# Kernel optimization log

Hardware: AMD Instinct MI355X
Metric: run time of the kernel (lower is better)

## Reference

```python
"""Hybrid streaming-encoder block: one DeepNorm post-LN layer with two parallel, gated token mixers.

Inputs:
  x          (BATCH, SEQ, D_MODEL) float32   frame features
  positions  (BATCH, SEQ) int32             absolute frame index (rotary phase of mixer B)
  weights    trunk-entry LayerNorm, per-layer stacked (leading DEPTH axis) parameters
Output:
  (BATCH, SEQ, D_MODEL) float32

Layer: h <- LN(alpha*h + W_out(sig(g_A)*P_A(A(h)*silu(z_A)) + sig(g_B)*P_B(B(h)*silu(z_B))))
  A: chunked attention, each frame sees its own chunk + 8 previous chunks, learned clipped
     relative-position bias per head (streaming Conformer / U2).
  B: multi-head latent attention (low-rank q and kv, decoupled shared rotary key), chunk-causal.
"""
import jax, jax.numpy as jnp
from jax import lax

D_MODEL = 1024
BATCH = 4
SEQ = 8192
DEPTH = 1

CHUNK = 64

A_HEADS = 8
A_HEAD_DIM = 64
A_WIDTH = A_HEADS * A_HEAD_DIM
A_LEFT_CHUNKS = 8
A_BAND = (A_LEFT_CHUNKS + 1) * CHUNK
REL_CLIP = 128

B_HEADS = 8
B_NOPE_DIM = 64
B_ROPE_DIM = 32
B_QK_DIM = B_NOPE_DIM + B_ROPE_DIM
B_V_DIM = 64
B_WIDTH = B_HEADS * B_V_DIM
Q_LORA = 256
KV_LORA = 128
ROPE_THETA = 10000.0
Q_BLOCK = 128

DEEPNORM_ALPHA = (2 * DEPTH) ** 0.25
DEEPNORM_BETA = (8 * DEPTH) ** -0.25
LN_EPS = 1e-5
RMS_EPS = 1e-6
NEG_INF = -1e30

IN_SPLITS = (A_WIDTH, A_WIDTH, A_WIDTH, A_WIDTH,
             Q_LORA, KV_LORA, B_ROPE_DIM, B_WIDTH,
             D_MODEL, D_MODEL)
IN_COLS = sum(IN_SPLITS)


def _split_points():
    pts, acc = [], 0
    for w in IN_SPLITS[:-1]:
        acc += w
        pts.append(acc)
    return pts


def layer_norm(x, g, b):
    xf = x.astype(jnp.float32)
    mu = jnp.mean(xf, axis=-1, keepdims=True)
    var = jnp.mean(jnp.square(xf - mu), axis=-1, keepdims=True)
    return ((xf - mu) * lax.rsqrt(var + LN_EPS) * g.astype(jnp.float32) + b.astype(jnp.float32)).astype(x.dtype)


def rms_norm(x, g):
    xf = x.astype(jnp.float32)
    return (xf * lax.rsqrt(jnp.mean(jnp.square(xf), axis=-1, keepdims=True) + RMS_EPS) * g.astype(jnp.float32)).astype(x.dtype)


def rope(x, positions):
    half = x.shape[-1] // 2
    inv_freq = ROPE_THETA ** (-jnp.arange(half, dtype=jnp.float32) / half)
    ang = positions.astype(jnp.float32)[..., None] * inv_freq
    cos = jnp.cos(ang)[:, :, None, :]
    sin = jnp.sin(ang)[:, :, None, :]
    x1 = x[..., :half].astype(jnp.float32)
    x2 = x[..., half:].astype(jnp.float32)
    return jnp.concatenate([x1 * cos - x2 * sin, x2 * cos + x1 * sin], axis=-1).astype(x.dtype)


def chunked_relpos_attention(q, k, v, rel_bias):
    B, S, H, Dh = q.shape
    n_chunks = S // CHUNK
    pad = A_LEFT_CHUNKS * CHUNK
    k_pad = jnp.pad(k, ((0, 0), (pad, 0), (0, 0), (0, 0)))
    v_pad = jnp.pad(v, ((0, 0), (pad, 0), (0, 0), (0, 0)))
    rel = jnp.clip(jnp.arange(CHUNK)[:, None] + pad - jnp.arange(A_BAND)[None, :], -REL_CLIP, REL_CLIP) + REL_CLIP
    bias = jnp.transpose(rel_bias[rel], (2, 0, 1)).astype(jnp.float32)
    scale = Dh ** -0.5

    def one_chunk(c):
        start = c * CHUNK
        qc = lax.dynamic_slice_in_dim(q, start, CHUNK, axis=1)
        kc = lax.dynamic_slice_in_dim(k_pad, start, A_BAND, axis=1)
        vc = lax.dynamic_slice_in_dim(v_pad, start, A_BAND, axis=1)
        s = jnp.einsum('bqhd,bkhd->bhqk', qc, kc).astype(jnp.float32) * scale + bias
        valid = (start - pad + jnp.arange(A_BAND)) >= 0
        s = jnp.where(valid[None, None, None, :], s, NEG_INF)
        p = jax.nn.softmax(s, axis=-1).astype(vc.dtype)
        return jnp.einsum('bhqk,bkhd->bqhd', p, vc)

    out = lax.map(one_chunk, jnp.arange(n_chunks))
    return jnp.transpose(out, (1, 0, 2, 3, 4)).reshape(B, S, H, Dh)


def chunk_causal_attention(q, k, v):
    B, S, H, Dqk = q.shape
    n_blocks = S // Q_BLOCK
    scale = Dqk ** -0.5
    key_chunk = jnp.arange(S) // CHUNK

    def one_block(i):
        start = i * Q_BLOCK
        qb = lax.dynamic_slice_in_dim(q, start, Q_BLOCK, axis=1)
        s = jnp.einsum('bqhd,bkhd->bhqk', qb, k).astype(jnp.float32) * scale
        q_chunk = (start + jnp.arange(Q_BLOCK)) // CHUNK
        mask = key_chunk[None, :] <= q_chunk[:, None]
        s = jnp.where(mask[None, None], s, NEG_INF)
        p = jax.nn.softmax(s, axis=-1).astype(v.dtype)
        return jnp.einsum('bhqk,bkhd->bqhd', p, v)

    out = lax.map(one_block, jnp.arange(n_blocks))
    return jnp.transpose(out, (1, 0, 2, 3, 4)).reshape(B, S, H, v.shape[-1])


def setup_inputs(seed: int = 0) -> dict:
    key = jax.random.key(seed)
    ks = jax.random.split(key, 16)
    f32 = jnp.float32
    nrm = lambda k, shape, s: jax.random.normal(k, shape, f32) * s
    return {
        "x": jax.random.normal(ks[0], (BATCH, SEQ, D_MODEL), f32),
        "positions": jnp.broadcast_to(jnp.arange(SEQ, dtype=jnp.int32), (BATCH, SEQ)),
        "ln_in_g": 1.0 + nrm(ks[1], (D_MODEL,), 0.01),
        "ln_in_b": nrm(ks[2], (D_MODEL,), 0.01),
        "w_in": nrm(ks[3], (DEPTH, D_MODEL, IN_COLS), D_MODEL ** -0.5),
        "b_in": nrm(ks[4], (DEPTH, IN_COLS), 0.01),
        "q_norm_g": 1.0 + nrm(ks[5], (DEPTH, Q_LORA), 0.01),
        "kv_norm_g": 1.0 + nrm(ks[6], (DEPTH, KV_LORA), 0.01),
        "w_uq": nrm(ks[7], (DEPTH, Q_LORA, B_HEADS * B_QK_DIM), Q_LORA ** -0.5),
        "w_ukv": nrm(ks[8], (DEPTH, KV_LORA, B_HEADS * (B_NOPE_DIM + B_V_DIM)), KV_LORA ** -0.5),
        "rel_bias": nrm(ks[9], (DEPTH, 2 * REL_CLIP + 1, A_HEADS), 0.2),
        "w_proj_a": nrm(ks[10], (DEPTH, A_WIDTH, D_MODEL), A_WIDTH ** -0.5 * DEEPNORM_BETA),
        "w_proj_b": nrm(ks[11], (DEPTH, B_WIDTH, D_MODEL), B_WIDTH ** -0.5 * DEEPNORM_BETA),
        "w_out": nrm(ks[12], (DEPTH, D_MODEL, D_MODEL), D_MODEL ** -0.5 * DEEPNORM_BETA),
        "ln_post_g": 1.0 + nrm(ks[13], (DEPTH, D_MODEL), 0.01),
        "ln_post_b": nrm(ks[14], (DEPTH, D_MODEL), 0.01),
    }


def reference(x, positions, ln_in_g, ln_in_b, w_in, b_in, q_norm_g, kv_norm_g, w_uq, w_ukv,
              rel_bias, w_proj_a, w_proj_b, w_out, ln_post_g, ln_post_b):
    B, S, _ = x.shape
    h = layer_norm(x, ln_in_g, ln_in_b)
    pts = _split_points()
    for l in range(DEPTH):
        proj = h @ w_in[l] + b_in[l]
        a_q, a_k, a_v, a_z, b_cq, b_ckv, b_kr, b_z, g_a, g_b = jnp.split(proj, pts, axis=-1)

        ya = chunked_relpos_attention(a_q.reshape(B, S, A_HEADS, A_HEAD_DIM),
                                      a_k.reshape(B, S, A_HEADS, A_HEAD_DIM),
                                      a_v.reshape(B, S, A_HEADS, A_HEAD_DIM), rel_bias[l])
        ya = (ya.reshape(B, S, A_WIDTH) * jax.nn.silu(a_z)) @ w_proj_a[l]

        cq = rms_norm(b_cq, q_norm_g[l])
        qb = (cq @ w_uq[l]).reshape(B, S, B_HEADS, B_QK_DIM)
        q_full = jnp.concatenate([qb[..., :B_NOPE_DIM], rope(qb[..., B_NOPE_DIM:], positions)], axis=-1)
        ckv = rms_norm(b_ckv, kv_norm_g[l])
        kv = (ckv @ w_ukv[l]).reshape(B, S, B_HEADS, B_NOPE_DIM + B_V_DIM)
        k_pe = rope(b_kr[:, :, None, :], positions)
        k_full = jnp.concatenate([kv[..., :B_NOPE_DIM],
                                  jnp.broadcast_to(k_pe, (B, S, B_HEADS, B_ROPE_DIM))], axis=-1)
        yb = chunk_causal_attention(q_full, k_full, kv[..., B_NOPE_DIM:])
        yb = (yb.reshape(B, S, B_WIDTH) * jax.nn.silu(b_z)) @ w_proj_b[l]

        mixed = jax.nn.sigmoid(g_a) * ya + jax.nn.sigmoid(g_b) * yb
        out = mixed @ w_out[l]
        h = layer_norm(DEEPNORM_ALPHA * h + out, ln_post_g[l], ln_post_b[l])
    return h
```

## Files before the change

### kernel.hip

```cpp
#include <hip/hip_runtime.h>
#include <hip/hip_cooperative_groups.h>
#include <cstdio>
#include <cstdint>
namespace cg = cooperative_groups;

#ifndef ONE_LAUNCH
#define ONE_LAUNCH 1
#endif

#define LAS __attribute__((address_space(3)))
typedef unsigned short bf16_t;
typedef short bf16x8 __attribute__((ext_vector_type(8)));
typedef short s16x4 __attribute__((ext_vector_type(4)));
typedef float f32x2 __attribute__((ext_vector_type(2)));
typedef float f32x4 __attribute__((ext_vector_type(4)));
typedef float f32x16 __attribute__((ext_vector_type(16)));
typedef unsigned u32x2 __attribute__((ext_vector_type(2)));
typedef unsigned u32x4 __attribute__((ext_vector_type(4)));

constexpr int NTOK = 32768, DMOD = 1024, SEQ = 8192;
constexpr int INC = 5024, INCP = 5120;
constexpr int C_AQ = 0, C_AK = 512, C_AV = 1024, C_AZ = 1536, C_CQ = 2048, C_CKV = 2304, C_KR = 2432, C_BZ = 2560, C_GA = 3072, C_GB = 4096;
constexpr float LOG2E = 1.4426950408889634f;
constexpr float C2A = 0.125f * LOG2E;
// ... 6 lines not shown
constexpr size_t WS_STAT = 2 * MiB;
constexpr size_t WS_RS = 2 * MiB + 512 * 1024;
constexpr size_t WS_WUQ = 3 * MiB;
constexpr size_t WS_WUKV = 3 * MiB + 512 * 1024;
constexpr size_t WS_WP = 4 * MiB;
constexpr size_t WS_WOUT = 6 * MiB;
constexpr size_t WS_CS = 8 * MiB;
constexpr size_t WS_WIN = 12 * MiB;
constexpr size_t WS_KPE = 22 * MiB;
constexpr size_t WS_HB = 24 * MiB;
constexpr size_t WS_QB = 24 * MiB;
constexpr size_t WS_KB = 88 * MiB;
constexpr size_t WS_VB = 120 * MiB;
constexpr size_t WS_MIX = 88 * MiB;
constexpr size_t WS_PROJ = 152 * MiB;
constexpr size_t WS_END = 472 * MiB;

__device__ __forceinline__ unsigned cvt_pk_bf16(float lo, float hi) { unsigned r; asm volatile("v_cvt_pk_bf16_f32 %0, %1, %2" : "=v"(r) : "v"(lo), "v"(hi)); return r; }
__device__ __forceinline__ float bf_lo(unsigned w) { return __uint_as_float(w << 16); }
__device__ __forceinline__ float bf_hi(unsigned w) { return __uint_as_float(w & 0xffff0000u); }
__device__ __forceinline__ float bf1(bf16_t b) { return __uint_as_float(((unsigned)b) << 16); }
__device__ __forceinline__ float wave_sum(float v) {
#pragma unroll
    for (int o = 1; o < 64; o <<= 1) v += __shfl_xor(v, o);
    return v;
}
__device__ __forceinline__ float sigmoidf_(float x) { return __builtin_amdgcn_rcpf(1.0f + __builtin_amdgcn_exp2f(-x * LOG2E)); }
#define LDS_WAIT() asm volatile("s_waitcnt lgkmcnt(0)" ::: "memory")

namespace pg8 {
// ... 93 lines not shown
#pragma unroll
            for (int m = 0; m < 4; ++m) { const size_t row = (size_t)(row0 + ai * HALF + m * 16); const bf16_t* rowp = PROJp + row * INCP + col0 + (SECOND ? C_GB : C_GA);
#pragma unroll
                for (int bj = 0; bj < 2; ++bj) { const u32x4 gt = *(const u32x4*)(rowp + bj * HALF); u32x4 pv = (u32x4){0u, 0u, 0u, 0u};
                    if (SECOND) pv = *(const u32x4*)(MIXp + row * DMOD + col0 + bj * HALF);
                    float o[8];
#pragma unroll
                    for (int j = 0; j < 4; ++j) { o[2 * j] = bf_lo(pv[j]) + acc[ai][bj][m][j >> 1][(j & 1) * 2] * bf_lo(gt[j]); o[2 * j + 1] = bf_hi(pv[j]) + acc[ai][bj][m][j >> 1][(j & 1) * 2 + 1] * bf_hi(gt[j]); }
                    u32x4 w; w.x = cvt_pk_bf16(o[0], o[1]); w.y = cvt_pk_bf16(o[2], o[3]); w.z = cvt_pk_bf16(o[4], o[5]); w.w = cvt_pk_bf16(o[6], o[7]);
                    *(u32x4*)(MIXp + row * DMOD + col0 + bj * HALF) = w; }
                asm volatile("" ::: "memory"); }
    }
};
struct EpiOut {
    static constexpr bool PERM = false; static constexpr int MID_T = -1;
    float* Y; const float* X; const float* stat; const float* g; const float* b;
    __device__ __forceinline__ void mid(Acc&, const Unit&, int, int, int, int) const {}
    __device__ __forceinline__ void operator()(const Acc& acc, const Unit& u, int wr, int wc, int fr, int fq) const {
        const int row0 = u.pm * BM + wr * 64 + fr; const int col0 = u.pn * BM + wc * 32 + 4 * fq;
        f32x4 gv[2][2], bv[2][2];
#pragma unroll
        for (int bj = 0; bj < 2; ++bj)
#pragma unroll
            for (int n = 0; n < 2; ++n) { gv[bj][n] = *(const f32x4*)(g + col0 + bj * HALF + n * 16) * ALPHA; bv[bj][n] = *(const f32x4*)(b + col0 + bj * HALF + n * 16) * ALPHA; }
#pragma unroll
        for (int ai = 0; ai < 2; ++ai)
#pragma unroll
            for (int m = 0; m < 4; ++m) { const size_t row = (size_t)(row0 + ai * HALF + m * 16); const f32x2 st = *(const f32x2*)(stat + 2 * row); const size_t off = row * DMOD + col0;
#pragma unroll
                for (int bj = 0; bj < 2; ++bj)
#pragma unroll
                    for (int n = 0; n < 2; ++n) { const f32x4 xv = *(const f32x4*)(X + off + bj * HALF + n * 16);
                        const f32x4 o = ((xv - st.x) * st.y) * gv[bj][n] + bv[bj][n] + acc[ai][bj][m][n];
                        *(f32x4*)(Y + off + bj * HALF + n * 16) = o; }
                asm volatile("" ::: "memory"); }
    }
};

template <class Epi, bool ALIGN_EPI = true, bool SP2 = true>
__device__ __forceinline__ void gemm_phase(LAS unsigned char* lds, const Gemm g, const StaticOrder& S, const Epi& E) {
    const int tid = threadIdx.x, wid = __builtin_amdgcn_readfirstlane(tid >> 6), lane = tid & 63, wr = wid >> 2, wc = wid & 3, fr = lane & 15, fq = lane >> 4;
    const int K = g.K, nt = K / BK;
    unsigned voffA[2], voffB[2];
#pragma unroll
    for (int i = 0; i < 2; ++i) { int R, C; stage_rc(tid * 16 + i * 8192, R, C); const int Rb = Epi::PERM ? ((R & ~31) + perm32(R & 31)) : R;
        voffA[i] = (unsigned)(R * g.lda + C) * 2u; voffB[i] = (unsigned)(Rb * g.ldb + C) * 2u; }
    const size_t kstep = (size_t)(BK * 2);
    const size_t hsA = (size_t)HALF * g.lda * 2, hsB = (size_t)HALF * g.ldb * 2;
    const size_t tsA = 2 * hsA, tsB = 2 * hsB;
// ... 77 lines not shown
#undef PG8_WAIT_L
#undef PG8_BAR
#undef PG8_SCHED
}
}

namespace att {
constexpr int KOFF = 0, KSLOT = 12288, VOFF = 24576, VSLOT = 8192, WSF = 40960, OST = 43008, TAB = 75776, LDS_END = 77824;
constexpr float THR = 8.0f;
__device__ __forceinline__ int crow(int r, int hi) { return (r & 3) + 8 * (r >> 2) + 4 * hi; }
typedef short v4i16_t __attribute__((ext_vector_type(4)));
__device__ __forceinline__ s16x4 vtr(const LAS char* p) { return __builtin_bit_cast(s16x4, __builtin_amdgcn_ds_read_tr16_b64_v4i16((LAS v4i16_t*)p)); }

struct Ptrs { const bf16_t* PROJ; const bf16_t* QB; const bf16_t* KB; const bf16_t* VB; const bf16_t* KPE; bf16_t* YAB; const float* relb; };

template <int MODE>
__device__ __forceinline__ void attn_unit(LAS char* lds, int b, int h, int qb, const Ptrs& P) {
    constexpr int ND0 = MODE ? 6 : 4;
    const int tid = threadIdx.x, lane = tid & 63, r32 = lane & 31, hi = lane >> 5; const int wid = __builtin_amdgcn_readfirstlane(tid >> 6);
    const size_t rowbase = (size_t)b * SEQ; const int q0 = qb * 256;
    const size_t qrow = rowbase + q0 + wid * 32 + r32;
    const bf16_t* Qp = MODE ? (P.QB + qrow * 768 + h * 96) : (P.PROJ + qrow * INCP + C_AQ + h * 64);
    bf16x8 qr[ND0];
#pragma unroll
    for (int d0 = 0; d0 < ND0; ++d0) qr[d0] = *(const bf16x8*)(Qp + d0 * 16 + hi * 8);
    const int cw = 4 * qb + (wid >> 1);
    const int t_first = MODE ? 0 : ((4 * qb - 8) > 0 ? (4 * qb - 8) : 0), t_last = 4 * qb + 3;
    const int skey = tid >> 3, sc = tid & 7;
    const size_t ldk = MODE ? 512 : INCP;
    const bf16_t* ksrc = MODE ? (P.KB + (rowbase + skey) * 512 + h * 64 + sc * 8) : (P.PROJ + (rowbase + skey) * INCP + C_AK + h * 64 + sc * 8);
    const bf16_t* vsrc = MODE ? (P.VB + (rowbase + skey) * 512 + h * 64 + sc * 8) : (P.PROJ + (rowbase + skey) * INCP + C_AV + h * 64 + sc * 8);
    const bf16_t* psrc = P.KPE + (rowbase + (tid >> 2)) * 32 + (tid & 3) * 8;
    const int kdst = sc * 1024 + skey * 16, vdst = (sc >> 2) * 4096 + skey * 64 + (sc & 3) * 16, pdst = (8 + (tid & 3)) * 1024 + (tid >> 2) * 16;
    LAS float* wsf = (LAS float*)(lds + WSF + wid * 256);
    LAS float* tab = (LAS float*)(lds + TAB);
    if (MODE == 0) { if (tid < 257) tab[tid] = P.relb[tid * 8 + h] * LOG2E; }
    u32x4 rk, rv, rp;
#define ATT_LOAD(t) do { rk = *(const u32x4*)(ksrc + (size_t)(t) * 64 * ldk); rv = *(const u32x4*)(vsrc + (size_t)(t) * 64 * ldk); \
        if (MODE == 1) { if (tid < 256) rp = *(const u32x4*)(psrc + (size_t)(t) * 64 * 32); } } while (0)
#define ATT_STORE(buf) do { *(LAS u32x4*)(lds + KOFF + (buf) * KSLOT + kdst) = rk; *(LAS u32x4*)(lds + VOFF + (buf) * VSLOT + vdst) = rv; \
        if (MODE == 1) { if (tid < 256) *(LAS u32x4*)(lds + KOFF + (buf) * KSLOT + pdst) = rp; } } while (0)
    ATT_LOAD(t_first); ATT_STORE(0);
    __syncthreads();
    float m_run = 0.f, l_run = 0.f; bool first = true;
    f32x16 o0, o1;
#pragma unroll
    for (int r = 0; r < 16; ++r) { o0[r] = 0.f; o1[r] = 0.f; }
    const int ql = (wid & 1) * 32 + r32;
    for (int t = t_first; t <= t_last; ++t) {
        const int buf = (t - t_first) & 1;
        if (t < t_last) ATT_LOAD(t + 1);
        const bool act = MODE ? (t <= cw) : (t <= cw && t >= cw - 8);
        if (act) {
            f32x16 p0, p1; const float nm = -m_run;
            if (MODE == 0) {
                const int dt = cw - t;
                if (dt >= 3) { const float bc = tab[256];
#pragma unroll
                    for (int r = 0; r < 16; ++r) { p0[r] = nm + bc; p1[r] = p0[r]; } }
                else {
#pragma unroll
                    for (int r = 0; r < 16; ++r) { const int d0_ = 64 * dt + ql - crow(r, hi); const int i0 = (d0_ < 128 ? d0_ : 128) + 128; const int d1_ = d0_ - 32; const int i1 = (d1_ < 128 ? d1_ : 128) + 128;
                        p0[r] = nm + tab[i0]; p1[r] = nm + tab[i1]; } }
            } else {
#pragma unroll
                for (int r = 0; r < 16; ++r) { p0[r] = nm; p1[r] = nm; } }
            const LAS char* kb = lds + KOFF + buf * KSLOT + hi * 1024 + r32 * 16;
#pragma unroll
            for (int d0 = 0; d0 < ND0; ++d0) {
                const bf16x8 a0 = *(const LAS bf16x8*)(kb + d0 * 2048), a1 = *(const LAS bf16x8*)(kb + d0 * 2048 + 512);
                p0 = __builtin_amdgcn_mfma_f32_32x32x16_bf16(a0, qr[d0], p0, 0, 0, 0);
                p1 = __builtin_amdgcn_mfma_f32_32x32x16_bf16(a1, qr[d0], p1, 0, 0, 0);
            }
            float rm = fmaxf(p0[0], p1[0]);
#pragma unroll
            for (int r = 1; r < 16; ++r) rm = fmaxf(rm, fmaxf(p0[r], p1[r]));
            rm = fmaxf(rm, __shfl_xor(rm, 32));
            if (first) {
                m_run += rm;
#pragma unroll
                for (int r = 0; r < 16; ++r) { p0[r] -= rm; p1[r] -= rm; }
                first = false;
            } else if (__any(rm > THR)) {
                const float dl = fmaxf(rm, 0.f); m_run += dl;
#pragma unroll
                for (int r = 0; r < 16; ++r) { p0[r] -= dl; p1[r] -= dl; }
                const float f = __builtin_amdgcn_exp2f(-dl); l_run *= f;
                if (hi == 0) wsf[r32] = f;
                LDS_WAIT();
#pragma unroll
                for (int r = 0; r < 16; ++r) { const float fr_ = wsf[crow(r, hi)]; o0[r] *= fr_; o1[r] *= fr_; }
            }
            float s = 0.f;
#pragma unroll
            for (int r = 0; r < 16; ++r) { p0[r] = __builtin_amdgcn_exp2f(p0[r]); p1[r] = __builtin_amdgcn_exp2f(p1[r]); s += p0[r] + p1[r]; }
            l_run += s;
            u32x4 pw[4];
#pragma unroll
            for (int j = 0; j < 4; ++j) { pw[0][j] = cvt_pk_bf16(p0[2 * j], p0[2 * j + 1]); pw[1][j] = cvt_pk_bf16(p0[8 + 2 * j], p0[9 + 2 * j]);
                pw[2][j] = cvt_pk_bf16(p1[2 * j], p1[2 * j + 1]); pw[3][j] = cvt_pk_bf16(p1[8 + 2 * j], p1[9 + 2 * j]); }
            const LAS char* vp = lds + VOFF + buf * VSLOT + ((lane >> 4) & 1) * 32 + (lane & 3) * 8 + (4 * hi + ((lane & 15) >> 2)) * 64;
#pragma unroll
            for (int ks = 0; ks < 4; ++ks) {
                const s16x4 l0 = vtr(vp + ks * 1024), h0 = vtr(vp + ks * 1024 + 512), l1 = vtr(vp + 4096 + ks * 1024), h1 = vtr(vp + 4096 + ks * 1024 + 512);
                const bf16x8 b0 = (bf16x8){l0[0], l0[1], l0[2], l0[3], h0[0], h0[1], h0[2], h0[3]}, b1 = (bf16x8){l1[0], l1[1], l1[2], l1[3], h1[0], h1[1], h1[2], h1[3]};
                const bf16x8 pa = __builtin_bit_cast(bf16x8, pw[ks]);
                o0 = __builtin_amdgcn_mfma_f32_32x32x16_bf16(pa, b0, o0, 0, 0, 0);
                o1 = __builtin_amdgcn_mfma_f32_32x32x16_bf16(pa, b1, o1, 0, 0, 0);
            }
        }
        if (t < t_last) ATT_STORE(buf ^ 1);
        __syncthreads();
    }
#undef ATT_LOAD
#undef ATT_STORE
    float lt = l_run + __shfl_xor(l_run, 32);
    if (hi == 0) wsf[32 + r32] = lt;
    LDS_WAIT();
    LAS bf16_t* stg = (LAS bf16_t*)(lds + OST + wid * 4096);
#pragma unroll
    for (int r = 0; r < 16; ++r) { const int orow = crow(r, hi); const float rl = 1.0f / wsf[32 + orow];
        stg[orow * 64 + r32] = (bf16_t)(cvt_pk_bf16(o0[r] * rl, 0.f) & 0xffffu); stg[orow * 64 + 32 + r32] = (bf16_t)(cvt_pk_bf16(o1[r] * rl, 0.f) & 0xffffu); }
    LDS_WAIT();
    const int zc = MODE ? C_BZ : C_AZ;
#pragma unroll
    for (int i = 0; i < 4; ++i) { const int row = i * 8 + (lane >> 3), ch = lane & 7; const u32x4 v = *(const LAS u32x4*)(stg + row * 64 + ch * 8);
        const size_t grow = rowbase + q0 + wid * 32 + row;
        const u32x4 z = *(const u32x4*)(P.PROJ + grow * INCP + zc + h * 64 + ch * 8); u32x4 w;
#pragma unroll
        for (int j = 0; j < 4; ++j) w[j] = cvt_pk_bf16(bf_lo(v[j]) * bf_lo(z[j]), bf_hi(v[j]) * bf_hi(z[j]));
        *(u32x4*)(P.YAB + grow * DMOD + (MODE ? 512 : 0) + h * 64 + ch * 8) = w; }
    __syncthreads();
}
}

template <int MAP>
// ... 13 lines not shown

__device__ __forceinline__ void grid_bar(unsigned* cnt, unsigned target) {
    asm volatile("s_waitcnt vmcnt(0)" ::: "memory");
    __syncthreads();
    if (threadIdx.x == 0) {
        __builtin_amdgcn_fence(__ATOMIC_RELEASE, "agent");
        asm volatile("s_waitcnt vmcnt(0)" ::: "memory");
        __hip_atomic_fetch_add(cnt, 1u, __ATOMIC_RELAXED, __HIP_MEMORY_SCOPE_AGENT);
        while (__hip_atomic_load(cnt, __ATOMIC_RELAXED, __HIP_MEMORY_SCOPE_AGENT) < target) __builtin_amdgcn_s_sleep(2);
        __builtin_amdgcn_fence(__ATOMIC_ACQUIRE, "agent");
        asm volatile("s_waitcnt vmcnt(0)" ::: "memory");
    }
    __syncthreads();
}

struct Args { const void* in[16]; float* out; unsigned char* ws; int lo, hi; };
constexpr int NPH = 8;
constexpr int LDS_BYTES = 135168;

__global__ void __launch_bounds__(512, 2) fwd(Args a) {
    extern __shared__ __attribute__((aligned(16))) unsigned char lds_raw[];
    LAS unsigned char* lds = (LAS unsigned char*)lds_raw;
    const int G = gridDim.x, bx = blockIdx.x;
    const int vcu = (G % 8 == 0) ? (bx % 8) * (G / 8) + bx / 8 : bx;
    const int NGW = G * 8, NGT = G * 512;
#define PH_IDS int tid = threadIdx.x; asm volatile("" : "+v"(tid)); const int lane = tid & 63, wave = __builtin_amdgcn_readfirstlane(tid >> 6); const int gw = vcu * 8 + wave, gt = bx * 512 + tid; (void)lane; (void)gw; (void)gt;
    unsigned char* ws = a.ws;
    const float* x = (const float*)a.in[0]; const int* pos = (const int*)a.in[1];
    const float* ln_in_g = (const float*)a.in[2]; const float* ln_in_b = (const float*)a.in[3];
    const float* w_in = (const float*)a.in[4]; const float* b_in = (const float*)a.in[5];
    const float* q_norm_g = (const float*)a.in[6]; const float* kv_norm_g = (const float*)a.in[7];
    const float* w_uq = (const float*)a.in[8]; const float* w_ukv = (const float*)a.in[9];
    const float* rel_bias = (const float*)a.in[10];
    const float* w_proj_a = (const float*)a.in[11]; const float* w_proj_b = (const float*)a.in[12]; const float* w_out = (const float*)a.in[13];
    const float* ln_post_g = (const float*)a.in[14]; const float* ln_post_b = (const float*)a.in[15];
    float* BIAS = (float*)(ws + WS_BIAS); float* STAT = (float*)(ws + WS_STAT); float* RS = (float*)(ws + WS_RS); float* CS = (float*)(ws + WS_CS);
    bf16_t* WUQ = (bf16_t*)(ws + WS_WUQ); bf16_t* WUKV = (bf16_t*)(ws + WS_WUKV); bf16_t* WP = (bf16_t*)(ws + WS_WP); bf16_t* WOUT = (bf16_t*)(ws + WS_WOUT); bf16_t* WIN = (bf16_t*)(ws + WS_WIN);
    bf16_t* KPE = (bf16_t*)(ws + WS_KPE); bf16_t* HB = (bf16_t*)(ws + WS_HB); bf16_t* QB = (bf16_t*)(ws + WS_QB); bf16_t* KB = (bf16_t*)(ws + WS_KB); bf16_t* VB = (bf16_t*)(ws + WS_VB);
    bf16_t* MIX = (bf16_t*)(ws + WS_MIX); bf16_t* PROJ = (bf16_t*)(ws + WS_PROJ); bf16_t* YAB = (bf16_t*)a.out;
    cg::grid_group grid = cg::this_grid();
    const int lo = a.lo, hi = a.hi;
#ifndef PHMASK
#define PHMASK 0xff
#endif
#define IN(k) (((PHMASK >> (k)) & 1) && lo <= (k) && (k) < hi)
    unsigned* barw = (unsigned*)ws;
#define SEAM(k) do { if (IN(k) && IN((k) + 1)) { if ((k) == 0) grid.sync(); else grid_bar(barw, (unsigned)(k) * (unsigned)G); } } while (0)

    if (IN(0)) {
        PH_IDS
        LAS float* scr = (LAS float*)(lds + wave * 16384);
// ... 26 lines not shown
#pragma unroll
            for (int j = 0; j < 4; ++j) { const f32x4 gv = ((const f32x4*)ln_in_g)[lane + 64 * j], bv = ((const f32x4*)ln_in_b)[lane + 64 * j]; const f32x4 hv = v[j] * rstd * gv + bv;
                u32x2 w; w.x = cvt_pk_bf16(hv.x, hv.y); w.y = cvt_pk_bf16(hv.z, hv.w); o8[64 * j] = w; }
        }
        __syncthreads();
    }
    SEAM(0);
    if (IN(1)) {
        pg8::Gemm g{HB, WIN, NTOK, INCP, 1024, 1024, 1024}; pg8::StaticOrder S; S.init(NTOK, INCP, G, bx);
        pg8::EpiProj E{PROJ, BIAS};
        pg8::gemm_phase<pg8::EpiProj>(lds, g, S, E);
    }
    SEAM(1);
    if (IN(2)) {
        PH_IDS
        for (int m = gw; m < NTOK; m += NGW) {
            const bf16_t* pr = PROJ + (size_t)m * INCP;
            const u32x2 cq = *((const u32x2*)(pr + C_CQ) + lane); const unsigned ck = *((const unsigned*)(pr + C_CKV) + lane);
            const float a0 = bf_lo(cq.x), a1 = bf_hi(cq.x), a2 = bf_lo(cq.y), a3 = bf_hi(cq.y), k0 = bf_lo(ck), k1 = bf_hi(ck);
            const float sq = wave_sum((a0 * a0 + a1 * a1) + (a2 * a2 + a3 * a3)), sk = wave_sum(k0 * k0 + k1 * k1);
            const float rq = 1.f / sqrtf(sq * (1.f / 256.f) + RMS_EPS), rk_ = 1.f / sqrtf(sk * (1.f / 128.f) + RMS_EPS);
            u32x2 cqn; cqn.x = cvt_pk_bf16(a0 * rq, a1 * rq); cqn.y = cvt_pk_bf16(a2 * rq, a3 * rq);
            *((u32x2*)(PROJ + (size_t)m * INCP + C_CQ) + lane) = cqn; *((unsigned*)(PROJ + (size_t)m * INCP + C_CKV) + lane) = cvt_pk_bf16(k0 * rk_, k1 * rk_);
            if (lane < 16) { const float x1 = bf1(pr[C_KR + lane]), x2 = bf1(pr[C_KR + 16 + lane]); const float c = CS[(size_t)m * 32 + lane], s = CS[(size_t)m * 32 + 16 + lane];
                KPE[(size_t)m * 32 + lane] = (bf16_t)(cvt_pk_bf16(x1 * c - x2 * s, 0.f) & 0xffffu); KPE[(size_t)m * 32 + 16 + lane] = (bf16_t)(cvt_pk_bf16(x2 * c + x1 * s, 0.f) & 0xffffu); }
        }
    }
    SEAM(2);
    if (IN(3)) {
        { pg8::Gemm g{PROJ + C_CQ, WUQ, NTOK, 768, 256, INCP, 256}; pg8::StaticOrder S; S.init(NTOK, 768, G, bx);
          pg8::EpiQ E{QB, RS, CS}; pg8::gemm_phase<pg8::EpiQ>(lds, g, S, E); }
        { pg8::Gemm g{PROJ + C_CKV, WUKV, NTOK, 1024, 256, INCP, 256}; pg8::StaticOrder S; S.init(NTOK, 1024, G, G - 1 - bx);
          pg8::EpiKV E{KB, VB, RS}; pg8::gemm_phase<pg8::EpiKV>(lds, g, S, E); }
    }
    SEAM(3);
    if (IN(4)) {
        att::Ptrs P{PROJ, QB, KB, VB, KPE, YAB, rel_bias};
        for (int j = vcu; j < 1024; j += G) { const int r = j >> 8, v = j & 255, bh = v >> 3, s = v & 7; const int qb = (r == 0) ? s : (r == 1) ? 15 - s : (r == 2) ? 16 + s : 31 - s;
            att::attn_unit<1>((LAS char*)lds, bh >> 3, bh & 7, qb, P); }
        for (int j = vcu; j < 1024; j += G) { const int bh = j >> 5, qb = j & 31; att::attn_unit<0>((LAS char*)lds, bh >> 3, bh & 7, qb, P); }
    }
    SEAM(4);
    if (IN(5)) {
        pg8::StaticOrder S; S.init(NTOK, 1024, G, bx);
        { pg8::Gemm g{YAB, WP, NTOK, 1024, 512, 1024, 1024}; pg8::EpiMix<0> E{MIX, PROJ}; pg8::gemm_phase<pg8::EpiMix<0>>(lds, g, S, E); }
        { pg8::Gemm g{YAB + 512, WP + 512, NTOK, 1024, 512, 1024, 1024}; pg8::EpiMix<1> E{MIX, PROJ}; pg8::gemm_phase<pg8::EpiMix<1>>(lds, g, S, E); }
    }
    SEAM(5);
    if (IN(6)) {
        pg8::Gemm g{MIX, WOUT, NTOK, 1024, 1024, 1024, 1024}; pg8::StaticOrder S; S.init(NTOK, 1024, G, bx);
        pg8::EpiOut E{a.out, x, STAT, ln_in_g, ln_in_b}; pg8::gemm_phase<pg8::EpiOut>(lds, g, S, E);
    }
    SEAM(6);
    if (IN(7)) {
        PH_IDS
        for (int m = gw; m < NTOK; m += NGW) {
            f32x4* xr = (f32x4*)(a.out + (size_t)m * DMOD) + lane; f32x4 v[4]; float s = 0.f;
#pragma unroll
            for (int j = 0; j < 4; ++j) { v[j] = xr[64 * j]; s += (v[j].x + v[j].y) + (v[j].z + v[j].w); }
            const float mean = wave_sum(s) * (1.f / DMOD); float s2 = 0.f;
#pragma unroll
            for (int j = 0; j < 4; ++j) { v[j] = v[j] - mean; s2 += (v[j].x * v[j].x + v[j].y * v[j].y) + (v[j].z * v[j].z + v[j].w * v[j].w); }
            const float rstd = 1.f / sqrtf(wave_sum(s2) * (1.f / DMOD) + LN_EPS);
#pragma unroll
            for (int j = 0; j < 4; ++j) { const f32x4 gv = ((const f32x4*)ln_post_g)[lane + 64 * j], bv = ((const f32x4*)ln_post_b)[lane + 64 * j]; xr[64 * j] = v[j] * rstd * gv + bv; }
        }
    }
#undef IN
#undef SEAM
}

extern "C" void kernel_launch(void* const* d_in, const int* in_sizes, int n_in, void* d_out, int out_size, void* d_ws, size_t ws_size, hipStream_t stream) {
    static int grid = 0;
    if (grid == 0) {
        if (n_in != 16 || out_size != NTOK * DMOD || ws_size < WS_END) { fprintf(stderr, "kernel_launch: unexpected shapes (n_in %d, out %d, ws %zu)\n", n_in, out_size, ws_size); grid = -1; return; }
        int dev = 0, cus = 0, per_cu = 0;
        hipGetDevice(&dev); hipDeviceGetAttribute(&cus, hipDeviceAttributeMultiprocessorCount, dev);
        hipFuncSetAttribute((const void*)fwd, hipFuncAttributeMaxDynamicSharedMemorySize, LDS_BYTES);
        hipOccupancyMaxActiveBlocksPerMultiprocessor(&per_cu, (const void*)fwd, 512, LDS_BYTES);
        (void)hipGetLastError();
        if (per_cu < 1) per_cu = 1;
        grid = cus;
        if (grid > cus * per_cu) grid = cus * per_cu;
    }
    if (grid < 0) return;
    hipMemsetAsync(d_ws, 0, 4096, stream);
    Args a{};
    for (int i = 0; i < 16; ++i) a.in[i] = d_in[i];
    a.out = (float*)d_out; a.ws = (unsigned char*)d_ws;
#if ONE_LAUNCH
    a.lo = 0; a.hi = NPH;
    void* args[] = {&a};
    hipError_t e = hipLaunchCooperativeKernel((const void*)fwd, dim3(grid), dim3(512), args, LDS_BYTES, stream);
    if (e != hipSuccess) fprintf(stderr, "cooperative launch failed: %s (grid %d)\n", hipGetErrorString(e), grid);
#else
    for (int p = 0; p < NPH; ++p) { a.lo = p; a.hi = p + 1; hipLaunchKernelGGL(fwd, dim3(grid), dim3(512), LDS_BYTES, stream, a); }
#endif
}
```

Baseline: 1.524 ms.

## Software-pipeline attention QK/softmax, fuse post-LN stats into out GEMM, vectorize RMS phase

The attention inner loop is restructured so that the QK^T MFMAs for tile t+1 are issued alongside the softmax and PV MFMAs for tile t. K and V loads are staggered by one extra step. The output-GEMM epilogue now writes per-row partial sums and sums of squares to a workspace, so the final LayerNorm phase skips its two wave reductions and handles two rows per wave using E[x^2]-mean^2. The RMS-norm/rope phase now processes four rows per wave with 16-byte loads. A probe-only selector and launch path are also added. The one-pass variance formula can lose precision, and the extra pipeline registers may reduce occupancy.

Result: faster. 1.443 ms (-5.3%).

```diff
diff --git a/kernel.hip b/kernel.hip
--- a/kernel.hip
+++ b/kernel.hip
@@ -44,6 +44,7 @@
 constexpr size_t WS_VB = 120 * MiB;
 constexpr size_t WS_MIX = 88 * MiB;
 constexpr size_t WS_PROJ = 152 * MiB;
+constexpr size_t WS_PART = 24 * MiB;
 constexpr size_t WS_END = 472 * MiB;
 
 __device__ __forceinline__ unsigned cvt_pk_bf16(float lo, float hi) { unsigned r; asm volatile("v_cvt_pk_bf16_f32 %0, %1, %2" : "=v"(r) : "v"(lo), "v"(hi)); return r; }
@@ -167,7 +168,7 @@
 };
 struct EpiOut {
     static constexpr bool PERM = false; static constexpr int MID_T = -1;
-    float* Y; const float* X; const float* stat; const float* g; const float* b;
+    float* Y; const float* X; const float* stat; const float* g; const float* b; float* part;
     __device__ __forceinline__ void mid(Acc&, const Unit&, int, int, int, int) const {}
     __device__ __forceinline__ void operator()(const Acc& acc, const Unit& u, int wr, int wc, int fr, int fq) const {
         const int row0 = u.pm * BM + wr * 64 + fr; const int col0 = u.pn * BM + wc * 32 + 4 * fq;
@@ -180,12 +181,16 @@
         for (int ai = 0; ai < 2; ++ai)
 #pragma unroll
             for (int m = 0; m < 4; ++m) { const size_t row = (size_t)(row0 + ai * HALF + m * 16); const f32x2 st = *(const f32x2*)(stat + 2 * row); const size_t off = row * DMOD + col0;
+                float s1 = 0.f, s2 = 0.f;
 #pragma unroll
                 for (int bj = 0; bj < 2; ++bj)
 #pragma unroll
                     for (int n = 0; n < 2; ++n) { const f32x4 xv = *(const f32x4*)(X + off + bj * HALF + n * 16);
                         const f32x4 o = ((xv - st.x) * st.y) * gv[bj][n] + bv[bj][n] + acc[ai][bj][m][n];
+                        s1 += (o[0] + o[1]) + (o[2] + o[3]); s2 += (o[0] * o[0] + o[1] * o[1]) + (o[2] * o[2] + o[3] * o[3]);
                         *(f32x4*)(Y + off + bj * HALF + n * 16) = o; }
+                s1 += __shfl_xor(s1, 16); s1 += __shfl_xor(s1, 32); s2 += __shfl_xor(s2, 16); s2 += __shfl_xor(s2, 32);
+                if (fq == 0) *(f32x2*)(part + row * 32 + (u.pn * 4 + wc) * 2) = (f32x2){s1, s2};
                 asm volatile("" ::: "memory"); }
     }
 };
@@ -293,6 +298,53 @@
 
 struct Ptrs { const bf16_t* PROJ; const bf16_t* QB; const bf16_t* KB; const bf16_t* VB; const bf16_t* KPE; bf16_t* YAB; const float* relb; };
 
+__device__ __forceinline__ float max3_(float a, float b, float c) { return fmaxf(fmaxf(a, b), c); }
+__device__ __forceinline__ float xhalf_max(float v) { auto rr = __builtin_amdgcn_permlane32_swap(__float_as_uint(v), __float_as_uint(v), false, false); return fmaxf(__uint_as_float(rr[0]), __uint_as_float(rr[1])); }
+__device__ __forceinline__ float xhalf_sum(float v) { auto rr = __builtin_amdgcn_permlane32_swap(__float_as_uint(v), __float_as_uint(v), false, false); return __uint_as_float(rr[0]) + __uint_as_float(rr[1]); }
+
+template <int MODE, bool DO_Q, bool DO_S>
+__device__ __forceinline__ void att_step(const LAS char* kb, const LAS char* vp, const bf16x8 (&qr)[MODE ? 6 : 4], f32x16& pc0, f32x16& pc1, f32x16& pn0, f32x16& pn1, f32x16& o0, f32x16& o1,
+                                         float& l_run, float nm, int dt, int ql, int hi, const LAS float* tab) {
+    constexpr int ND0 = MODE ? 6 : 4;
+    if (DO_Q) {
+        if (MODE == 0) {
+            if (dt >= 3) { const float bc = nm + tab[256];
+#pragma unroll
+                for (int r = 0; r < 16; ++r) { pn0[r] = bc; pn1[r] = bc; } }
+            else {
+#pragma unroll
+                for (int r = 0; r < 16; ++r) { const int d0_ = 64 * dt + ql - crow(r, hi); const int i0 = (d0_ < 128 ? d0_ : 128) + 128; const int d1_ = d0_ - 32; const int i1 = (d1_ < 128 ? d1_ : 128) + 128;
+                    pn0[r] = nm + tab[i0]; pn1[r] = nm + tab[i1]; } }
+        } else {
+#pragma unroll
+            for (int r = 0; r < 16; ++r) { pn0[r] = nm; pn1[r] = nm; } }
+#pragma unroll
+        for (int d0 = 0; d0 < ND0; ++d0) {
+            const bf16x8 a0 = *(const LAS bf16x8*)(kb + d0 * 2048), a1 = *(const LAS bf16x8*)(kb + d0 * 2048 + 512);
+            pn0 = __builtin_amdgcn_mfma_f32_32x32x16_bf16(a0, qr[d0], pn0, 0, 0, 0);
+            pn1 = __builtin_amdgcn_mfma_f32_32x32x16_bf16(a1, qr[d0], pn1, 0, 0, 0);
+        }
+    }
+    if (DO_S) {
+        float s0 = 0.f;
+#pragma unroll
+        for (int r = 0; r < 16; ++r) { pc0[r] = __builtin_amdgcn_exp2f(pc0[r]); pc1[r] = __builtin_amdgcn_exp2f(pc1[r]); s0 += pc0[r]; s0 += pc1[r]; }
+        l_run += s0;
+        u32x4 pw[4];
+#pragma unroll
+        for (int j = 0; j < 4; ++j) { pw[0][j] = cvt_pk_bf16(pc0[2 * j], pc0[2 * j + 1]); pw[1][j] = cvt_pk_bf16(pc0[8 + 2 * j], pc0[9 + 2 * j]);
+            pw[2][j] = cvt_pk_bf16(pc1[2 * j], pc1[2 * j + 1]); pw[3][j] = cvt_pk_bf16(pc1[8 + 2 * j], pc1[9 + 2 * j]); }
+#pragma unroll
+        for (int ks = 0; ks < 4; ++ks) {
+            const s16x4 l0 = vtr(vp + ks * 1024), h0 = vtr(vp + ks * 1024 + 512), l1 = vtr(vp + 4096 + ks * 1024), h1 = vtr(vp + 4096 + ks * 1024 + 512);
+            const bf16x8 b0 = (bf16x8){l0[0], l0[1], l0[2], l0[3], h0[0], h0[1], h0[2], h0[3]}, b1 = (bf16x8){l1[0], l1[1], l1[2], l1[3], h1[0], h1[1], h1[2], h1[3]};
+            const bf16x8 pa = __builtin_bit_cast(bf16x8, pw[ks]);
+            o0 = __builtin_amdgcn_mfma_f32_32x32x16_bf16(pa, b0, o0, 0, 0, 0);
+            o1 = __builtin_amdgcn_mfma_f32_32x32x16_bf16(pa, b1, o1, 0, 0, 0);
+        }
+    }
+}
+
 template <int MODE>
 __device__ __forceinline__ void attn_unit(LAS char* lds, int b, int h, int qb, const Ptrs& P) {
     constexpr int ND0 = MODE ? 6 : 4;
@@ -305,6 +357,7 @@
     for (int d0 = 0; d0 < ND0; ++d0) qr[d0] = *(const bf16x8*)(Qp + d0 * 16 + hi * 8);
     const int cw = 4 * qb + (wid >> 1);
     const int t_first = MODE ? 0 : ((4 * qb - 8) > 0 ? (4 * qb - 8) : 0), t_last = 4 * qb + 3;
+    const int w_lo = MODE ? 0 : (cw - 8);
     const int skey = tid >> 3, sc = tid & 7;
     const size_t ldk = MODE ? 512 : INCP;
     const bf16_t* ksrc = MODE ? (P.KB + (rowbase + skey) * 512 + h * 64 + sc * 8) : (P.PROJ + (rowbase + skey) * INCP + C_AK + h * 64 + sc * 8);
@@ -315,90 +368,68 @@
     LAS float* tab = (LAS float*)(lds + TAB);
     if (MODE == 0) { if (tid < 257) tab[tid] = P.relb[tid * 8 + h] * LOG2E; }
     u32x4 rk, rv, rp;
-#define ATT_LOAD(t) do { rk = *(const u32x4*)(ksrc + (size_t)(t) * 64 * ldk); rv = *(const u32x4*)(vsrc + (size_t)(t) * 64 * ldk); \
-        if (MODE == 1) { if (tid < 256) rp = *(const u32x4*)(psrc + (size_t)(t) * 64 * 32); } } while (0)
-#define ATT_STORE(buf) do { *(LAS u32x4*)(lds + KOFF + (buf) * KSLOT + kdst) = rk; *(LAS u32x4*)(lds + VOFF + (buf) * VSLOT + vdst) = rv; \
-        if (MODE == 1) { if (tid < 256) *(LAS u32x4*)(lds + KOFF + (buf) * KSLOT + pdst) = rp; } } while (0)
-    ATT_LOAD(t_first); ATT_STORE(0);
+#define ATT_LOADK(t) do { rk = *(const u32x4*)(ksrc + (size_t)(t) * 64 * ldk); if (MODE == 1) { if (tid < 256) rp = *(const u32x4*)(psrc + (size_t)(t) * 64 * 32); } } while (0)
+#define ATT_LOADV(t) do { rv = *(const u32x4*)(vsrc + (size_t)(t) * 64 * ldk); } while (0)
+#define ATT_STOREK(buf) do { *(LAS u32x4*)(lds + KOFF + (buf) * KSLOT + kdst) = rk; if (MODE == 1) { if (tid < 256) *(LAS u32x4*)(lds + KOFF + (buf) * KSLOT + pdst) = rp; } } while (0)
+#define ATT_STOREV(buf) do { *(LAS u32x4*)(lds + VOFF + (buf) * VSLOT + vdst) = rv; } while (0)
+    ATT_LOADK(t_first); ATT_STOREK(t_first & 1);
     __syncthreads();
     float m_run = 0.f, l_run = 0.f; bool first = true;
-    f32x16 o0, o1;
-#pragma unroll
-    for (int r = 0; r < 16; ++r) { o0[r] = 0.f; o1[r] = 0.f; }
+    f32x16 o0, o1, pc0, pc1, pn0, pn1;
+#pragma unroll
+    for (int r = 0; r < 16; ++r) { o0[r] = 0.f; o1[r] = 0.f; pc0[r] = 0.f; pc1[r] = 0.f; pn0[r] = 0.f; pn1[r] = 0.f; }
     const int ql = (wid & 1) * 32 + r32;
-    for (int t = t_first; t <= t_last; ++t) {
-        const int buf = (t - t_first) & 1;
-        if (t < t_last) ATT_LOAD(t + 1);
-        const bool act = MODE ? (t <= cw) : (t <= cw && t >= cw - 8);
-        if (act) {
-            f32x16 p0, p1; const float nm = -m_run;
-            if (MODE == 0) {
-                const int dt = cw - t;
-                if (dt >= 3) { const float bc = tab[256];
-#pragma unroll
-                    for (int r = 0; r < 16; ++r) { p0[r] = nm + bc; p1[r] = p0[r]; } }
-                else {
-#pragma unroll
-                    for (int r = 0; r < 16; ++r) { const int d0_ = 64 * dt + ql - crow(r, hi); const int i0 = (d0_ < 128 ? d0_ : 128) + 128; const int d1_ = d0_ - 32; const int i1 = (d1_ < 128 ? d1_ : 128) + 128;
-                        p0[r] = nm + tab[i0]; p1[r] = nm + tab[i1]; } }
-            } else {
-#pragma unroll
-                for (int r = 0; r < 16; ++r) { p0[r] = nm; p1[r] = nm; } }
-            const LAS char* kb = lds + KOFF + buf * KSLOT + hi * 1024 + r32 * 16;
-#pragma unroll
-            for (int d0 = 0; d0 < ND0; ++d0) {
-                const bf16x8 a0 = *(const LAS bf16x8*)(kb + d0 * 2048), a1 = *(const LAS bf16x8*)(kb + d0 * 2048 + 512);
-                p0 = __builtin_amdgcn_mfma_f32_32x32x16_bf16(a0, qr[d0], p0, 0, 0, 0);
-                p1 = __builtin_amdgcn_mfma_f32_32x32x16_bf16(a1, qr[d0], p1, 0, 0, 0);
+    const LAS char* kb0 = lds + KOFF + hi * 1024 + r32 * 16;
+    const LAS char* vp0 = lds + VOFF + ((lane >> 4) & 1) * 32 + (lane & 3) * 8 + (4 * hi + ((lane & 15) >> 2)) * 64;
+#pragma unroll 2
+    for (int t = t_first - 1; t <= t_last; ++t) {
+        const bool ldk2 = (t + 2 <= t_last), ldv1 = (t + 1 <= t_last);
+        if (ldk2) ATT_LOADK(t + 2);
+        if (ldv1) ATT_LOADV(t + 1);
+        const bool actS = (t >= t_first) && (t >= w_lo) && (t <= cw);
+        const bool actQ = (t + 1 >= w_lo) && (t + 1 <= cw);
+        if (actS) {
+            float rm = max3_(pc0[0], pc1[0], pc0[1]);
+#pragma unroll
+            for (int r = 1; r < 15; r += 2) rm = max3_(rm, pc1[r], pc0[r + 1]);
+#pragma unroll
+            for (int r = 2; r < 16; r += 2) rm = max3_(rm, pc1[r], pc0[r + 1 < 16 ? r + 1 : r]);
+            rm = fmaxf(rm, pc1[15]);
+            rm = xhalf_max(rm);
+            if (first || __any(rm > THR)) {
+                const float dl = first ? rm : fmaxf(rm, 0.f); m_run += dl;
+#pragma unroll
+                for (int r = 0; r < 16; ++r) { pc0[r] -= dl; pc1[r] -= dl; }
+                if (!first) {
+                    const float f = __builtin_amdgcn_exp2f(-dl); l_run *= f;
+                    if (hi == 0) wsf[r32] = f;
+                    LDS_WAIT();
+#pragma unroll
+                    for (int r = 0; r < 16; ++r) { const float fr_ = wsf[crow(r, hi)]; o0[r] *= fr_; o1[r] *= fr_; }
+                }
+                first = false;
             }
-            float rm = fmaxf(p0[0], p1[0]);
-#pragma unroll
-            for (int r = 1; r < 16; ++r) rm = fmaxf(rm, fmaxf(p0[r], p1[r]));
-            rm = fmaxf(rm, __shfl_xor(rm, 32));
-            if (first) {
-                m_run += rm;
-#pragma unroll
-                for (int r = 0; r < 16; ++r) { p0[r] -= rm; p1[r] -= rm; }
-                first = false;
-            } else if (__any(rm > THR)) {
-                const float dl = fmaxf(rm, 0.f); m_run += dl;
-#pragma unroll
-                for (int r = 0; r < 16; ++r) { p0[r] -= dl; p1[r] -= dl; }
-                const float f = __builtin_amdgcn_exp2f(-dl); l_run *= f;
-                if (hi == 0) wsf[r32] = f;
-                LDS_WAIT();
-#pragma unroll
-                for (int r = 0; r < 16; ++r) { const float fr_ = wsf[crow(r, hi)]; o0[r] *= fr_; o1[r] *= fr_; }
-            }
-            float s = 0.f;
-#pragma unroll
-            for (int r = 0; r < 16; ++r) { p0[r] = __builtin_amdgcn_exp2f(p0[r]); p1[r] = __builtin_amdgcn_exp2f(p1[r]); s += p0[r] + p1[r]; }
-            l_run += s;
-            u32x4 pw[4];
-#pragma unroll
-            for (int j = 0; j < 4; ++j) { pw[0][j] = cvt_pk_bf16(p0[2 * j], p0[2 * j + 1]); pw[1][j] = cvt_pk_bf16(p0[8 + 2 * j], p0[9 + 2 * j]);
-                pw[2][j] = cvt_pk_bf16(p1[2 * j], p1[2 * j + 1]); pw[3][j] = cvt_pk_bf16(p1[8 + 2 * j], p1[9 + 2 * j]); }
-            const LAS char* vp = lds + VOFF + buf * VSLOT + ((lane >> 4) & 1) * 32 + (lane & 3) * 8 + (4 * hi + ((lane & 15) >> 2)) * 64;
-#pragma unroll
-            for (int ks = 0; ks < 4; ++ks) {
-                const s16x4 l0 = vtr(vp + ks * 1024), h0 = vtr(vp + ks * 1024 + 512), l1 = vtr(vp + 4096 + ks * 1024), h1 = vtr(vp + 4096 + ks * 1024 + 512);
-                const bf16x8 b0 = (bf16x8){l0[0], l0[1], l0[2], l0[3], h0[0], h0[1], h0[2], h0[3]}, b1 = (bf16x8){l1[0], l1[1], l1[2], l1[3], h1[0], h1[1], h1[2], h1[3]};
-                const bf16x8 pa = __builtin_bit_cast(bf16x8, pw[ks]);
-                o0 = __builtin_amdgcn_mfma_f32_32x32x16_bf16(pa, b0, o0, 0, 0, 0);
-                o1 = __builtin_amdgcn_mfma_f32_32x32x16_bf16(pa, b1, o1, 0, 0, 0);
-            }
-        }
-        if (t < t_last) ATT_STORE(buf ^ 1);
+        }
+        const LAS char* kb = kb0 + ((t + 1) & 1) * KSLOT; const LAS char* vp = vp0 + (t & 1) * VSLOT;
+        const float nm = -m_run; const int dt = cw - (t + 1);
+        if (actS && actQ) att_step<MODE, true, true>(kb, vp, qr, pc0, pc1, pn0, pn1, o0, o1, l_run, nm, dt, ql, hi, tab);
+        else if (actS) att_step<MODE, false, true>(kb, vp, qr, pc0, pc1, pn0, pn1, o0, o1, l_run, nm, dt, ql, hi, tab);
+        else if (actQ) att_step<MODE, true, false>(kb, vp, qr, pc0, pc1, pn0, pn1, o0, o1, l_run, nm, dt, ql, hi, tab);
+        pc0 = pn0; pc1 = pn1;
+        if (ldk2) ATT_STOREK(t & 1);
+        if (ldv1) ATT_STOREV((t + 1) & 1);
         __syncthreads();
     }
-#undef ATT_LOAD
-#undef ATT_STORE
-    float lt = l_run + __shfl_xor(l_run, 32);
+#undef ATT_LOADK
+#undef ATT_LOADV
+#undef ATT_STOREK
+#undef ATT_STOREV
+    const float lt = xhalf_sum(l_run);
     if (hi == 0) wsf[32 + r32] = lt;
     LDS_WAIT();
     LAS bf16_t* stg = (LAS bf16_t*)(lds + OST + wid * 4096);
 #pragma unroll
-    for (int r = 0; r < 16; ++r) { const int orow = crow(r, hi); const float rl = 1.0f / wsf[32 + orow];
+    for (int r = 0; r < 16; ++r) { const int orow = crow(r, hi); const float rl = __builtin_amdgcn_rcpf(wsf[32 + orow]);
         stg[orow * 64 + r32] = (bf16_t)(cvt_pk_bf16(o0[r] * rl, 0.f) & 0xffffu); stg[orow * 64 + 32 + r32] = (bf16_t)(cvt_pk_bf16(o1[r] * rl, 0.f) & 0xffffu); }
     LDS_WAIT();
     const int zc = MODE ? C_BZ : C_AZ;
@@ -442,7 +473,7 @@
     __syncthreads();
 }
 
-struct Args { const void* in[16]; float* out; unsigned char* ws; int lo, hi; };
+struct Args { const void* in[16]; float* out; unsigned char* ws; int lo, hi, sel, pad; };
 constexpr int NPH = 8;
 constexpr int LDS_BYTES = 135168;
 
@@ -462,7 +493,7 @@
     const float* rel_bias = (const float*)a.in[10];
     const float* w_proj_a = (const float*)a.in[11]; const float* w_proj_b = (const float*)a.in[12]; const float* w_out = (const float*)a.in[13];
     const float* ln_post_g = (const float*)a.in[14]; const float* ln_post_b = (const float*)a.in[15];
-    float* BIAS = (float*)(ws + WS_BIAS); float* STAT = (float*)(ws + WS_STAT); float* RS = (float*)(ws + WS_RS); float* CS = (float*)(ws + WS_CS);
+    float* BIAS = (float*)(ws + WS_BIAS); float* STAT = (float*)(ws + WS_STAT); float* RS = (float*)(ws + WS_RS); float* CS = (float*)(ws + WS_CS); float* PART = (float*)(ws + WS_PART);
     bf16_t* WUQ = (bf16_t*)(ws + WS_WUQ); bf16_t* WUKV = (bf16_t*)(ws + WS_WUKV); bf16_t* WP = (bf16_t*)(ws + WS_WP); bf16_t* WOUT = (bf16_t*)(ws + WS_WOUT); bf16_t* WIN = (bf16_t*)(ws + WS_WIN);
     bf16_t* KPE = (bf16_t*)(ws + WS_KPE); bf16_t* HB = (bf16_t*)(ws + WS_HB); bf16_t* QB = (bf16_t*)(ws + WS_QB); bf16_t* KB = (bf16_t*)(ws + WS_KB); bf16_t* VB = (bf16_t*)(ws + WS_VB);
     bf16_t* MIX = (bf16_t*)(ws + WS_MIX); bf16_t* PROJ = (bf16_t*)(ws + WS_PROJ); bf16_t* YAB = (bf16_t*)a.out;
@@ -519,16 +550,25 @@
     SEAM(1);
     if (IN(2)) {
         PH_IDS
-        for (int m = gw; m < NTOK; m += NGW) {
-            const bf16_t* pr = PROJ + (size_t)m * INCP;
-            const u32x2 cq = *((const u32x2*)(pr + C_CQ) + lane); const unsigned ck = *((const unsigned*)(pr + C_CKV) + lane);
-            const float a0 = bf_lo(cq.x), a1 = bf_hi(cq.x), a2 = bf_lo(cq.y), a3 = bf_hi(cq.y), k0 = bf_lo(ck), k1 = bf_hi(ck);
-            const float sq = wave_sum((a0 * a0 + a1 * a1) + (a2 * a2 + a3 * a3)), sk = wave_sum(k0 * k0 + k1 * k1);
+        const int sub = lane >> 4, l16 = lane & 15;
+        for (int m0 = gw * 4; m0 < NTOK; m0 += NGW * 4) {
+            const int m = m0 + sub; bf16_t* pr = PROJ + (size_t)m * INCP;
+            const u32x4 q0 = *((const u32x4*)(pr + C_CQ) + l16), q1 = *((const u32x4*)(pr + C_CQ) + 16 + l16);
+            const u32x4 kk = *((const u32x4*)(pr + C_CKV) + l16);
+            float x1 = 0.f, x2 = 0.f, cc = 0.f, ss = 0.f;
+            { x1 = bf1(pr[C_KR + l16]); x2 = bf1(pr[C_KR + 16 + l16]); cc = CS[(size_t)m * 32 + l16]; ss = CS[(size_t)m * 32 + 16 + l16]; }
+            float sq = 0.f, sk = 0.f;
+#pragma unroll
+            for (int j = 0; j < 4; ++j) { const float a0 = bf_lo(q0[j]), a1 = bf_hi(q0[j]), a2 = bf_lo(q1[j]), a3 = bf_hi(q1[j]), k0 = bf_lo(kk[j]), k1 = bf_hi(kk[j]);
+                sq += (a0 * a0 + a1 * a1) + (a2 * a2 + a3 * a3); sk += k0 * k0 + k1 * k1; }
+#pragma unroll
+            for (int o = 1; o < 16; o <<= 1) { sq += __shfl_xor(sq, o); sk += __shfl_xor(sk, o); }
             const float rq = 1.f / sqrtf(sq * (1.f / 256.f) + RMS_EPS), rk_ = 1.f / sqrtf(sk * (1.f / 128.f) + RMS_EPS);
-            u32x2 cqn; cqn.x = cvt_pk_bf16(a0 * rq, a1 * rq); cqn.y = cvt_pk_bf16(a2 * rq, a3 * rq);
-            *((u32x2*)(PROJ + (size_t)m * INCP + C_CQ) + lane) = cqn; *((unsigned*)(PROJ + (size_t)m * INCP + C_CKV) + lane) = cvt_pk_bf16(k0 * rk_, k1 * rk_);
-            if (lane < 16) { const float x1 = bf1(pr[C_KR + lane]), x2 = bf1(pr[C_KR + 16 + lane]); const float c = CS[(size_t)m * 32 + lane], s = CS[(size_t)m * 32 + 16 + lane];
-                KPE[(size_t)m * 32 + lane] = (bf16_t)(cvt_pk_bf16(x1 * c - x2 * s, 0.f) & 0xffffu); KPE[(size_t)m * 32 + 16 + lane] = (bf16_t)(cvt_pk_bf16(x2 * c + x1 * s, 0.f) & 0xffffu); }
+            u32x4 o0, o1, o2;
+#pragma unroll
+            for (int j = 0; j < 4; ++j) { o0[j] = cvt_pk_bf16(bf_lo(q0[j]) * rq, bf_hi(q0[j]) * rq); o1[j] = cvt_pk_bf16(bf_lo(q1[j]) * rq, bf_hi(q1[j]) * rq); o2[j] = cvt_pk_bf16(bf_lo(kk[j]) * rk_, bf_hi(kk[j]) * rk_); }
+            *((u32x4*)(pr + C_CQ) + l16) = o0; *((u32x4*)(pr + C_CQ) + 16 + l16) = o1; *((u32x4*)(pr + C_CKV) + l16) = o2;
+            KPE[(size_t)m * 32 + l16] = (bf16_t)(cvt_pk_bf16(x1 * cc - x2 * ss, 0.f) & 0xffffu); KPE[(size_t)m * 32 + 16 + l16] = (bf16_t)(cvt_pk_bf16(x2 * cc + x1 * ss, 0.f) & 0xffffu);
         }
     }
     SEAM(2);
@@ -541,9 +581,9 @@
     SEAM(3);
     if (IN(4)) {
         att::Ptrs P{PROJ, QB, KB, VB, KPE, YAB, rel_bias};
-        for (int j = vcu; j < 1024; j += G) { const int r = j >> 8, v = j & 255, bh = v >> 3, s = v & 7; const int qb = (r == 0) ? s : (r == 1) ? 15 - s : (r == 2) ? 16 + s : 31 - s;
+        if (a.sel & 1) for (int j = vcu; j < 1024; j += G) { const int r = j >> 8, v = j & 255, bh = v >> 3, s = v & 7; const int qb = (r == 0) ? s : (r == 1) ? 15 - s : (r == 2) ? 16 + s : 31 - s;
             att::attn_unit<1>((LAS char*)lds, bh >> 3, bh & 7, qb, P); }
-        for (int j = vcu; j < 1024; j += G) { const int bh = j >> 5, qb = j & 31; att::attn_unit<0>((LAS char*)lds, bh >> 3, bh & 7, qb, P); }
+        if (a.sel & 2) for (int j = vcu; j < 1024; j += G) { const int bh = j >> 5, qb = j & 31; att::attn_unit<0>((LAS char*)lds, bh >> 3, bh & 7, qb, P); }
     }
     SEAM(4);
     if (IN(5)) {
@@ -554,21 +594,27 @@
     SEAM(5);
     if (IN(6)) {
         pg8::Gemm g{MIX, WOUT, NTOK, 1024, 1024, 1024, 1024}; pg8::StaticOrder S; S.init(NTOK, 1024, G, bx);
-        pg8::EpiOut E{a.out, x, STAT, ln_in_g, ln_in_b}; pg8::gemm_phase<pg8::EpiOut>(lds, g, S, E);
+        pg8::EpiOut E{a.out, x, STAT, ln_in_g, ln_in_b, PART}; pg8::gemm_phase<pg8::EpiOut>(lds, g, S, E);
     }
     SEAM(6);
     if (IN(7)) {
         PH_IDS
-        for (int m = gw; m < NTOK; m += NGW) {
-            f32x4* xr = (f32x4*)(a.out + (size_t)m * DMOD) + lane; f32x4 v[4]; float s = 0.f;
-#pragma unroll
-            for (int j = 0; j < 4; ++j) { v[j] = xr[64 * j]; s += (v[j].x + v[j].y) + (v[j].z + v[j].w); }
-            const float mean = wave_sum(s) * (1.f / DMOD); float s2 = 0.f;
-#pragma unroll
-            for (int j = 0; j < 4; ++j) { v[j] = v[j] - mean; s2 += (v[j].x * v[j].x + v[j].y * v[j].y) + (v[j].z * v[j].z + v[j].w * v[j].w); }
-            const float rstd = 1.f / sqrtf(wave_sum(s2) * (1.f / DMOD) + LN_EPS);
-#pragma unroll
-            for (int j = 0; j < 4; ++j) { const f32x4 gv = ((const f32x4*)ln_post_g)[lane + 64 * j], bv = ((const f32x4*)ln_post_b)[lane + 64 * j]; xr[64 * j] = v[j] * rstd * gv + bv; }
+        f32x4 gv[4], bv[4];
+#pragma unroll
+        for (int j = 0; j < 4; ++j) { gv[j] = ((const f32x4*)ln_post_g)[lane + 64 * j]; bv[j] = ((const f32x4*)ln_post_b)[lane + 64 * j]; }
+        for (int m = gw * 2; m < NTOK; m += NGW * 2) {
+            f32x4* xr0 = (f32x4*)(a.out + (size_t)m * DMOD) + lane; f32x4* xr1 = xr0 + 256; f32x4 v0[4], v1[4];
+#pragma unroll
+            for (int j = 0; j < 4; ++j) { v0[j] = xr0[64 * j]; v1[j] = xr1[64 * j]; }
+            const float pp = (lane < 32) ? PART[(size_t)m * 32 + lane] : PART[(size_t)(m + 1) * 32 + (lane - 32)];
+            float e = pp;
+#pragma unroll
+            for (int o = 2; o < 32; o <<= 1) e += __shfl_xor(e, o);
+            const float sum0 = __shfl(e, 0), sq0 = __shfl(e, 1), sum1 = __shfl(e, 32), sq1 = __shfl(e, 33);
+            const float mean0 = sum0 * (1.f / DMOD), mean1 = sum1 * (1.f / DMOD);
+            const float rstd0 = 1.f / sqrtf(fmaxf(sq0 * (1.f / DMOD) - mean0 * mean0, 0.f) + LN_EPS), rstd1 = 1.f / sqrtf(fmaxf(sq1 * (1.f / DMOD) - mean1 * mean1, 0.f) + LN_EPS);
+#pragma unroll
+            for (int j = 0; j < 4; ++j) { xr0[64 * j] = (v0[j] - mean0) * rstd0 * gv[j] + bv[j]; xr1[64 * j] = (v1[j] - mean1) * rstd1 * gv[j] + bv[j]; }
         }
     }
 #undef IN
@@ -593,6 +639,10 @@
     Args a{};
     for (int i = 0; i < 16; ++i) a.in[i] = d_in[i];
     a.out = (float*)d_out; a.ws = (unsigned char*)d_ws;
+    a.sel = 3;
+#if defined(PROBE_PHASE)
+    { Args pa = a; pa.lo = PROBE_PHASE; pa.hi = PROBE_PHASE + 1; pa.sel = PROBE_SEL; hipLaunchKernelGGL(fwd, dim3(grid), dim3(512), LDS_BYTES, stream, pa); }
+#endif
 #if ONE_LAUNCH
     a.lo = 0; a.hi = NPH;
     void* args[] = {&a};
```
